# Performance work log

Measured on AMD Instinct MI355X. Metric: run time of the kernel, lower is better.

## Reference

```python
"""Hybrid decoder trunk: DEPTH layers, each with four parallel causal token mixers plus a squared-ReLU MLP.

Each layer: h = RMSNorm(x); one combined projection of h gives q/k/v for four mixers
(stick-breaking attention, dilated sliding-window attention, forgetting attention,
differential attention), FoX forget logits and per-branch gate logits. Every branch output
(256 wide) is projected to D_MODEL, the branches are merged by per-channel sigmoid gates, and
one output projection is added to the residual. Then x += W_down relu(W_up RMSNorm(x))^2.
A final RMSNorm is applied. Input x: (BATCH, SEQ, D_MODEL) float32. Output: same shape.
"""
import math
import jax, jax.numpy as jnp
from jax import lax
import numpy as np

D_MODEL = 1024
BATCH = 8
SEQ = 2048
DEPTH = 2

HEAD_DIM = 64
BLOCK_Q = 128
N_SB_HEADS = 4
DIL_PATTERNS = ((128, 1), (512, 4), (2048, 16))
N_DIL_GROUPS = len(DIL_PATTERNS)
N_DIL_HEADS = 4
N_FOX_HEADS = 4
N_DIFF_HEADS = 4
DIFF_QK_DIM = HEAD_DIM // 2
N_BRANCH = 4
BRANCH_WIDTH = 4 * HEAD_DIM
D_FF = 4 * D_MODEL
RMS_EPS = 1e-6
N_ALIBI = N_DIL_GROUPS * N_DIL_HEADS + N_DIFF_HEADS

SB_W = N_SB_HEADS * HEAD_DIM
DIL_W = N_DIL_GROUPS * N_DIL_HEADS * HEAD_DIM
FOX_W = N_FOX_HEADS * HEAD_DIM
DIFF_QK_W = N_DIFF_HEADS * 2 * DIFF_QK_DIM
DIFF_V_W = N_DIFF_HEADS * HEAD_DIM
GATE_W = N_BRANCH * D_MODEL
SPLIT_SIZES = (SB_W,) * 3 + (DIL_W,) * 3 + (FOX_W,) * 3 + (N_FOX_HEADS,) + (DIFF_QK_W, DIFF_QK_W, DIFF_V_W) + (GATE_W,)
D_IN = sum(SPLIT_SIZES)
SPLIT_OFFSETS = tuple(sum(SPLIT_SIZES[:i + 1]) for i in range(len(SPLIT_SIZES) - 1))


def rms_norm(x, g):
    xf = x.astype(jnp.float32)
    y = xf * lax.rsqrt(jnp.mean(xf * xf, axis=-1, keepdims=True) + RMS_EPS)
    return (y * g.astype(jnp.float32)).astype(x.dtype)


def alibi_slopes():
    return jnp.asarray(2.0 ** (-8.0 * np.arange(1, N_ALIBI + 1) / N_ALIBI), dtype=jnp.float32)


def _stick_breaking(q_blk, k, v, dist):
    z = jnp.einsum('bqhd,bshd->bhqs', q_blk, k).astype(jnp.float32) * (HEAD_DIM ** -0.5)
    strict = dist > 0
    log_keep = jnp.where(strict, jax.nn.log_sigmoid(-z), 0.0)
    log_between = lax.cumsum(log_keep, axis=3, reverse=True) - log_keep
    a = jnp.where(strict, jnp.exp(jax.nn.log_sigmoid(z) + log_between), 0.0)
    return jnp.einsum('bhqs,bshd->bqhd', a.astype(v.dtype), v)


def _dilated(q_blk, k, v, t_idx, slopes):
    outs, lses = [], []
    for g, (window, dil) in enumerate(DIL_PATTERNS):
        dists = dil * jnp.arange(window // dil + 1)
        idx = t_idx[:, None] - dists[None, :]
        valid = idx >= 0
        idx = jnp.maximum(idx, 0)
        kg = jnp.take(k[:, :, g], idx, axis=1)
        vg = jnp.take(v[:, :, g], idx, axis=1)
        s = jnp.einsum('bqhd,bqnhd->bhqn', q_blk[:, :, g], kg).astype(jnp.float32) * (HEAD_DIM ** -0.5)
        s = s - slopes[g][:, None, None] * dists.astype(jnp.float32)
        s = jnp.where(valid, s, -jnp.inf)
        lse = jax.nn.logsumexp(s, axis=-1)
        p = jnp.exp(s - lse[..., None])
        outs.append(jnp.einsum('bhqn,bqnhd->bqhd', p.astype(v.dtype), vg))
        lses.append(lse)
    alpha = jax.nn.softmax(jnp.stack(lses, axis=0), axis=0)
    alpha = jnp.transpose(alpha, (0, 1, 3, 2))[..., None]
    return jnp.sum(alpha.astype(v.dtype) * jnp.stack(outs, axis=0), axis=0)


def _forgetting(q_blk, k, v, cum_blk, cum, dist):
    s = jnp.einsum('bqhd,bshd->bhqs', q_blk, k).astype(jnp.float32) * (HEAD_DIM ** -0.5)
    s = s + jnp.transpose(cum_blk, (0, 2, 1))[..., None] - jnp.transpose(cum, (0, 2, 1))[:, :, None, :]
    p = jax.nn.softmax(jnp.where(dist >= 0, s, -jnp.inf), axis=-1)
    return jnp.einsum('bhqs,bshd->bqhd', p.astype(v.dtype), v)


def _differential(q_blk, k, v, dist, slopes, lam):
    s = jnp.einsum('bqhcd,bshcd->bchqs', q_blk, k).astype(jnp.float32) * (DIFF_QK_DIM ** -0.5)
    s = s - slopes[:, None, None] * dist.astype(jnp.float32)
    p = jax.nn.softmax(jnp.where(dist >= 0, s, -jnp.inf), axis=-1)
    w = p[:, 0] - lam * p[:, 1]
    return jnp.einsum('bhqs,bshd->bqhd', w.astype(v.dtype), v)


def _token_mixers(h, w_in, b_forget, lam, diff_g, diff_out_scale, slopes_dil, slopes_diff):
    bsz, seq, _ = h.shape
    proj = h @ w_in
    (qa, ka, va, qb, kb, vb, qc, kc, vc, f_logit, qd, kd, vd, gate_logit) = jnp.split(proj, SPLIT_OFFSETS, axis=-1)
    qa, ka, va = (a.reshape(bsz, seq, N_SB_HEADS, HEAD_DIM) for a in (qa, ka, va))
    qb, kb, vb = (a.reshape(bsz, seq, N_DIL_GROUPS, N_DIL_HEADS, HEAD_DIM) for a in (qb, kb, vb))
    qc, kc, vc = (a.reshape(bsz, seq, N_FOX_HEADS, HEAD_DIM) for a in (qc, kc, vc))
    qd, kd = (a.reshape(bsz, seq, N_DIFF_HEADS, 2, DIFF_QK_DIM) for a in (qd, kd))
    vd = vd.reshape(bsz, seq, N_DIFF_HEADS, HEAD_DIM)
    log_f = jax.nn.log_sigmoid(f_logit.astype(jnp.float32) + b_forget.astype(jnp.float32))
    cum = jnp.cumsum(log_f, axis=1)
    s_idx = jnp.arange(seq)

    def block(q0):
        t_idx = q0 + jnp.arange(BLOCK_Q)
        dist = t_idx[:, None] - s_idx[None, :]
        sl = lambda a: lax.dynamic_slice_in_dim(a, q0, BLOCK_Q, axis=1)
        return (_stick_breaking(sl(qa), ka, va, dist),
                _dilated(sl(qb), kb, vb, t_idx, slopes_dil),
                _forgetting(sl(qc), kc, vc, sl(cum), cum, dist),
                _differential(sl(qd), kd, vd, dist, slopes_diff, lam))

    o_a, o_b, o_c, o_d = lax.map(block, jnp.arange(seq // BLOCK_Q) * BLOCK_Q)
    unblock = lambda o: jnp.moveaxis(o, 0, 1).reshape(bsz, seq, o.shape[3], o.shape[4])
    o_d = rms_norm(unblock(o_d), diff_g) * diff_out_scale
    ys = jnp.stack([unblock(o_a), unblock(o_b), unblock(o_c), o_d], axis=2)
    return ys.reshape(bsz, seq, N_BRANCH, BRANCH_WIDTH), gate_logit


def setup_inputs(seed: int = 0) -> dict:
    key = jax.random.key(seed)
    ks = jax.random.split(key, 16)
    nrm = lambda k, shape, scale: jax.random.normal(k, shape, jnp.float32) * scale
    return {
        'x': nrm(ks[0], (BATCH, SEQ, D_MODEL), 1.0),
        'mix_norm_g': 1.0 + nrm(ks[1], (DEPTH, D_MODEL), 0.05),
        'w_in': nrm(ks[2], (DEPTH, D_MODEL, D_IN), D_MODEL ** -0.5),
        'b_forget': jax.random.uniform(ks[3], (DEPTH, N_FOX_HEADS), jnp.float32, 1.0, 4.0),
        'lambda_q1': nrm(ks[4], (DEPTH, DIFF_QK_DIM), 0.1),
        'lambda_k1': nrm(ks[5], (DEPTH, DIFF_QK_DIM), 0.1),
        'lambda_q2': nrm(ks[6], (DEPTH, DIFF_QK_DIM), 0.1),
        'lambda_k2': nrm(ks[7], (DEPTH, DIFF_QK_DIM), 0.1),
        'diff_norm_g': 1.0 + nrm(ks[8], (DEPTH, HEAD_DIM), 0.05),
        'w_branch': nrm(ks[9], (DEPTH, N_BRANCH, BRANCH_WIDTH, D_MODEL), BRANCH_WIDTH ** -0.5),
        'w_out': nrm(ks[10], (DEPTH, D_MODEL, D_MODEL), D_MODEL ** -0.5),
        'mlp_norm_g': 1.0 + nrm(ks[11], (DEPTH, D_MODEL), 0.05),
        'w_up': nrm(ks[12], (DEPTH, D_MODEL, D_FF), D_MODEL ** -0.5),
        'w_down': nrm(ks[13], (DEPTH, D_FF, D_MODEL), D_FF ** -0.5),
        'final_norm_g': 1.0 + nrm(ks[14], (D_MODEL,), 0.05),
    }


def reference(x, mix_norm_g, w_in, b_forget, lambda_q1, lambda_k1, lambda_q2, lambda_k2, diff_norm_g, w_branch, w_out, mlp_norm_g, w_up, w_down, final_norm_g):
    bsz, seq, _ = x.shape
    slopes = alibi_slopes()
    n0, n1 = N_DIL_HEADS, N_DIL_HEADS + N_DIFF_HEADS
    slopes_dil = jnp.stack([slopes[:n0], slopes[n1:n1 + N_DIL_HEADS], slopes[n1 + N_DIL_HEADS:]], axis=0)
    slopes_diff = slopes[n0:n1]
    for l in range(DEPTH):
        lambda_init = 0.8 - 0.6 * math.exp(-0.3 * l)
        lam = (jnp.exp(jnp.sum(lambda_q1[l].astype(jnp.float32) * lambda_k1[l].astype(jnp.float32)))
               - jnp.exp(jnp.sum(lambda_q2[l].astype(jnp.float32) * lambda_k2[l].astype(jnp.float32))) + lambda_init)
        h = rms_norm(x, mix_norm_g[l])
        ys, gate_logit = _token_mixers(h, w_in[l], b_forget[l], lam, diff_norm_g[l], 1.0 - lambda_init, slopes_dil, slopes_diff)
        branch = jnp.einsum('bsnc,ncd->bsnd', ys, w_branch[l])
        gates = jax.nn.sigmoid(gate_logit.reshape(bsz, seq, N_BRANCH, D_MODEL))
        x = x + jnp.sum(gates * branch, axis=2) @ w_out[l]
        h = rms_norm(x, mlp_norm_g[l])
        x = x + jnp.square(jax.nn.relu(h @ w_up[l])) @ w_down[l]
    return rms_norm(x, final_norm_g)
```

## Files before the change

kernel.hip:

```cpp
#include <hip/hip_runtime.h>
#include <hip/hip_cooperative_groups.h>
#include <cstdio>
#include <cstdint>
namespace cg = cooperative_groups;

#define LAS __attribute__((address_space(3)))
typedef unsigned short bf16_t;
typedef short bf16x8 __attribute__((ext_vector_type(8)));
typedef float f32x4 __attribute__((ext_vector_type(4)));
typedef float f32x16 __attribute__((ext_vector_type(16)));
typedef unsigned u32x4 __attribute__((ext_vector_type(4)));
typedef unsigned u32x2 __attribute__((ext_vector_type(2)));
typedef float f32x2_t __attribute__((ext_vector_type(2)));
typedef __bf16 bf16x2_t __attribute__((ext_vector_type(2)));

constexpr int DM = 1024, BATCH = 8, SEQ = 2048, DEPTH = 2, TOK = BATCH * SEQ, DFF = 4096, DIN = 8708;
constexpr int HT = TOK / 2;
constexpr int NPROJ = 35 * 256;
constexpr int LDQK = 12 * 256;
constexpr float LOG2E = 1.4426950408889634f, LN2 = 0.6931471805599453f;
constexpr float RMS_EPS = 1e-6f;

constexpr size_t MiB = 1u << 20;
constexpr size_t WS_CTL = 0, CTL_BYTES = 65536;
constexpr int CW_BAR = 4096;
constexpr size_t WS_SSQ = 1 * MiB;
constexpr size_t WS_WIN = 2 * MiB;
constexpr size_t WS_WUP = WS_WIN, WS_WDN = WS_WIN + 8 * MiB;
constexpr size_t WS_WB = 20 * MiB;
constexpr size_t WS_WOUT = 24 * MiB;
constexpr size_t WS_XB = 26 * MiB;
constexpr size_t WS_MERGED = 58 * MiB;
constexpr size_t WS_YS = 90 * MiB;
constexpr size_t WS_DILO = 106 * MiB;
constexpr size_t WS_LSE = 118 * MiB;
constexpr size_t WS_LSE2 = 118 * MiB + 512 * 1024;
constexpr size_t WS_FL = 119 * MiB + 512 * 1024;
constexpr size_t WS_QK = 120 * MiB;
constexpr size_t WS_VT = 168 * MiB;
constexpr size_t WS_GATE = 192 * MiB;
constexpr size_t WS_HMLP = 120 * MiB;
constexpr size_t WS_END = 256 * MiB;

constexpr int LDS_BYTES = 147456;
constexpr int NWAVES = 8;

__device__ __forceinline__ unsigned cvtpk(float lo, float hi) { f32x2_t v = {lo, hi}; bf16x2_t b = __builtin_convertvector(v, bf16x2_t); return __builtin_bit_cast(unsigned, b); }
__device__ __forceinline__ float bflo(unsigned w) { return __uint_as_float(w << 16); }
__device__ __forceinline__ float bfhi(unsigned w) { return __uint_as_float(w & 0xffff0000u); }
__device__ __forceinline__ float ex2(float x) { return __builtin_amdgcn_exp2f(x); }
__device__ __forceinline__ float lg2(float x) { return __builtin_amdgcn_logf(x); }
__device__ __forceinline__ float x32_sum(float v) { auto r = __builtin_amdgcn_permlane32_swap(__float_as_uint(v), __float_as_uint(v), false, false); return __uint_as_float(r[0]) + __uint_as_float(r[1]); }
__device__ __forceinline__ float x32_max(float v) { auto r = __builtin_amdgcn_permlane32_swap(__float_as_uint(v), __float_as_uint(v), false, false); return fmaxf(__uint_as_float(r[0]), __uint_as_float(r[1])); }
__device__ __forceinline__ float x32_partner(float v, int hi) { auto r = __builtin_amdgcn_permlane32_swap(__float_as_uint(v), __float_as_uint(v), false, false); return hi ? __uint_as_float(r[0]) : __uint_as_float(r[1]); }
template <int X> __device__ __forceinline__ float swz_xor(float v) { return __uint_as_float((unsigned)__builtin_amdgcn_ds_swizzle((int)__float_as_uint(v), (X << 10) | 0x1f)); }
__device__ __forceinline__ float x16_sum(float v) { return v + swz_xor<16>(v); }
__device__ __forceinline__ float wave_sum(float v) { v += swz_xor<1>(v); v += swz_xor<2>(v); v += swz_xor<4>(v); v += swz_xor<8>(v); v += swz_xor<16>(v); return x32_sum(v); }

namespace pg8 {
constexpr int BM = 256, BK = 64, HALF = 128, HTB = HALF * BK * 2, STAGE_BYTES = 8 * HTB, NXCD = 8, WGM = 8;
__host__ __device__ __forceinline__ int lds_byte(int r, int c) { const int st = (r >> 4) * 2 + (c >> 5), rr = r & 15, cc = c & 31, ob = rr * 64 + cc * 2; return st * 1024 + (ob ^ (((ob >> 9) & 1) << 5)); }
// ... 102 lines not shown
#undef PG8_SB
#undef PG8_STAGE
#undef PG8_LDA
#undef PG8_LDB
#undef PG8_MMA
#undef PG8_WAIT_V
#undef PG8_WAIT_L
#undef PG8_BAR
#undef PG8_SCHED
#undef PG8_UA
#undef PG8_UB
}

__device__ __forceinline__ float row_rstd(const float* ssq, int row, int fq) {
    const f32x4 a = *(const f32x4*)(ssq + (size_t)row * 16 + 4 * fq);
    float s = (a[0] + a[1]) + (a[2] + a[3]);
    s = x16_sum(s); s = x32_sum(s);
    return __builtin_amdgcn_rsqf(s * (1.0f / DM) + RMS_EPS);
}
__device__ __forceinline__ int pos16(int o) { return 8 * ((o >> 2) & 1) + 4 * (o >> 3) + (o & 3); }

struct EpiProj {
    static constexpr bool PERM = true;
    const float* ssq; int row_base; bf16_t* QK; bf16_t* VT; float* FL; bf16_t* GATE;
    __device__ __forceinline__ void operator()(const f32x4 (&acc)[2][2][4][2], const Unit& u, int wr, int wc, int fr, int fq) const {
        const int pn = u.pn;
        const int lrow0 = u.pm * BM + wr * 64 + fr;
        float rs[2][4];
#pragma unroll
        for (int ai = 0; ai < 2; ++ai)
#pragma unroll
            for (int m = 0; m < 4; ++m) rs[ai][m] = row_rstd(ssq, row_base + lrow0 + ai * HALF + m * 16, fq);
        const int cin = wc * 32 + 8 * fq;
        if (pn >= 19) {
#pragma unroll
            for (int ai = 0; ai < 2; ++ai)
#pragma unroll
                for (int m = 0; m < 4; ++m) { const int lrow = lrow0 + ai * HALF + m * 16; const float s = rs[ai][m];
#pragma unroll
                    for (int bj = 0; bj < 2; ++bj) { const f32x4 v0 = acc[ai][bj][m][0] * s, v1 = acc[ai][bj][m][1] * s;
                        u32x4 w; w.x = cvtpk(v0[0], v0[1]); w.y = cvtpk(v0[2], v0[3]); w.z = cvtpk(v1[0], v1[1]); w.w = cvtpk(v1[2], v1[3]);
                        *(u32x4*)(GATE + (size_t)lrow * 4096 + (pn - 19) * 256 + bj * HALF + cin) = w; } }
        } else if (pn == 18) {
            if (wc == 0 && fq == 0) {
#pragma unroll
                for (int ai = 0; ai < 2; ++ai)
#pragma unroll
                    for (int m = 0; m < 4; ++m) { const int lrow = lrow0 + ai * HALF + m * 16; *(f32x4*)(FL + (size_t)lrow * 4) = acc[ai][0][m][0] * rs[ai][m]; }
            }
        } else if (pn == 2 || (pn >= 9 && pn <= 11) || pn == 14 || pn == 17) {
            int vhb, rsh;
            if (pn == 2) { vhb = 0; rsh = 0; } else if (pn == 14) { vhb = 16; rsh = 0; } else if (pn == 17) { vhb = 20; rsh = 0; } else { const int gI = pn - 9; vhb = 4 + 4 * gI; rsh = 2 * gI; }
            const int slsh = 11 - rsh, rmask = (1 << rsh) - 1;
#pragma unroll
            for (int ai = 0; ai < 2; ++ai)
#pragma unroll
                for (int m = 0; m < 4; ++m) { const int lrow = lrow0 + ai * HALF + m * 16; const float s = rs[ai][m];
                    const int bl = lrow >> 11, t = lrow & (SEQ - 1); int p = ((t & rmask) << slsh) + (t >> rsh); p = (p & ~15) | pos16(p & 15);
                    bf16_t* base = VT + (size_t)bl * 24 * 64 * SEQ + p;
#pragma unroll
                    for (int bj = 0; bj < 2; ++bj) { const int c0 = bj * HALF + cin; bf16_t* bp = base + (size_t)(vhb * 64 + c0) * SEQ;
                        const f32x4 v0 = acc[ai][bj][m][0] * s, v1 = acc[ai][bj][m][1] * s;
                        const unsigned w0 = cvtpk(v0[0], v0[1]), w1 = cvtpk(v0[2], v0[3]), w2 = cvtpk(v1[0], v1[1]), w3 = cvtpk(v1[2], v1[3]);
                        bp[0 * SEQ] = (bf16_t)(w0 & 0xffff); bp[1 * SEQ] = (bf16_t)(w0 >> 16); bp[2 * SEQ] = (bf16_t)(w1 & 0xffff); bp[3 * SEQ] = (bf16_t)(w1 >> 16);
                        bp[4 * SEQ] = (bf16_t)(w2 & 0xffff); bp[5 * SEQ] = (bf16_t)(w2 >> 16); bp[6 * SEQ] = (bf16_t)(w3 & 0xffff); bp[7 * SEQ] = (bf16_t)(w3 >> 16); } }
        } else {
            int slot, rsh = 0;
            if (pn <= 1) slot = pn; else if (pn <= 8) { slot = pn - 1; const int gI = (pn - 3) % 3; rsh = 2 * gI; } else if (pn <= 13) slot = pn - 4; else slot = pn - 5;
            const int slsh = 11 - rsh, rmask = (1 << rsh) - 1;
#pragma unroll
            for (int ai = 0; ai < 2; ++ai)
#pragma unroll
                for (int m = 0; m < 4; ++m) { const int lrow = lrow0 + ai * HALF + m * 16; const float s = rs[ai][m];
                    const int bl = lrow >> 11, t = lrow & (SEQ - 1); const int prow = bl * SEQ + ((t & rmask) << slsh) + (t >> rsh);
#pragma unroll
                    for (int bj = 0; bj < 2; ++bj) { const f32x4 v0 = acc[ai][bj][m][0] * s, v1 = acc[ai][bj][m][1] * s;
                        u32x4 w; w.x = cvtpk(v0[0], v0[1]); w.y = cvtpk(v0[2], v0[3]); w.z = cvtpk(v1[0], v1[1]); w.w = cvtpk(v1[2], v1[3]);
                        *(u32x4*)(QK + (size_t)prow * LDQK + slot * 256 + bj * HALF + cin) = w; } }
        }
    }
};

struct EpiBranch {
    static constexpr bool PERM = true;
    const bf16_t* GATE; bf16_t* MERGED; int row_base;
    __device__ __forceinline__ static float sg(float g) { return __builtin_amdgcn_rcpf(1.0f + ex2(-g * LOG2E)); }
    __device__ __forceinline__ static u32x4 mix(const u32x4 ga, const u32x4 gb, const u32x4 ow, const f32x4 a0, const f32x4 a1, const f32x4 b0, const f32x4 b1) {
        const float o0 = sg(bflo(ga.x)) * a0[0] + sg(bflo(gb.x)) * b0[0] + bflo(ow.x), o1 = sg(bfhi(ga.x)) * a0[1] + sg(bfhi(gb.x)) * b0[1] + bfhi(ow.x);
        const float o2 = sg(bflo(ga.y)) * a0[2] + sg(bflo(gb.y)) * b0[2] + bflo(ow.y), o3 = sg(bfhi(ga.y)) * a0[3] + sg(bfhi(gb.y)) * b0[3] + bfhi(ow.y);
        const float o4 = sg(bflo(ga.z)) * a1[0] + sg(bflo(gb.z)) * b1[0] + bflo(ow.z), o5 = sg(bfhi(ga.z)) * a1[1] + sg(bfhi(gb.z)) * b1[1] + bfhi(ow.z);
        const float o6 = sg(bflo(ga.w)) * a1[2] + sg(bflo(gb.w)) * b1[2] + bflo(ow.w), o7 = sg(bfhi(ga.w)) * a1[3] + sg(bfhi(gb.w)) * b1[3] + bfhi(ow.w);
        u32x4 w; w.x = cvtpk(o0, o1); w.y = cvtpk(o2, o3); w.z = cvtpk(o4, o5); w.w = cvtpk(o6, o7); return w;
    }
    __device__ __forceinline__ void operator()(const f32x4 (&acc)[2][2][4][2], const Unit& u, int wr, int wc, int fr, int fq) const {
        const int p = u.aux; const int lrow0 = u.pm * BM + wr * 64 + fr; const int d0 = u.pn * 128 + wc * 32 + 8 * fq;
        const bf16_t* gbase = GATE + (size_t)lrow0 * 4096 + (2 * p) * 1024 + d0; bf16_t* mbase = MERGED + (size_t)(row_base + lrow0) * DM + d0;
        const u32x4 zero = {0u, 0u, 0u, 0u};
#pragma unroll
        for (int ai = 0; ai < 2; ++ai)
#pragma unroll
            for (int mp = 0; mp < 2; ++mp) {
// ... 92 lines not shown
    const int c = lane & 7, bj = n & 1, pair = n >> 1;
    const u32x4 zero = {0u, 0u, 0u, 0u};
#pragma unroll
    for (int j = 0; j < 4; ++j) { const int nn = (lane >> 3) + 8 * j; const LAS float* sp = scr + (8 * c) * 33 + nn; const int d = n0 + nn;
        u32x4 o; o.x = cvtpk(sp[0 * 33], sp[1 * 33]); o.y = cvtpk(sp[2 * 33], sp[3 * 33]); o.z = cvtpk(sp[4 * 33], sp[5 * 33]); o.w = cvtpk(sp[6 * 33], sp[7 * 33]);
        bf16_t* row = WBP + ((size_t)((pair * 8 + (d >> 7)) * 256 + bj * 128 + (d & 127))) * 512 + k0 + 8 * c;
        *(u32x4*)(row + 256 * bj) = o; *(u32x4*)(row + 256 * (1 - bj)) = zero; }
    asm volatile("s_waitcnt lgkmcnt(0)" ::: "memory");
}

#define MFMA32(a, b, c) __builtin_amdgcn_mfma_f32_32x32x16_bf16((a), (b), (c), 0, 0, 0)
__device__ __forceinline__ bf16x8 ld16(const bf16_t* p) { return *(const bf16x8*)p; }
__device__ __forceinline__ bf16x8 pack8(const f32x16& s, int b) { u32x4 w; w.x = cvtpk(s[b], s[b + 1]); w.y = cvtpk(s[b + 2], s[b + 3]); w.z = cvtpk(s[b + 4], s[b + 5]); w.w = cvtpk(s[b + 6], s[b + 7]); return __builtin_bit_cast(bf16x8, w); }
__device__ __forceinline__ int crow(int r, int hi) { return (r & 3) + 8 * (r >> 2) + 4 * hi; }
__device__ __forceinline__ void store_o(bf16_t* orow, const f32x16& o0, const f32x16& o1, int hi) {
#pragma unroll
    for (int g = 0; g < 4; ++g) {
        u32x2 a; a.x = cvtpk(o0[4 * g], o0[4 * g + 1]); a.y = cvtpk(o0[4 * g + 2], o0[4 * g + 3]); *(u32x2*)(orow + 8 * g + 4 * hi) = a;
        u32x2 b; b.x = cvtpk(o1[4 * g], o1[4 * g + 1]); b.y = cvtpk(o1[4 * g + 2], o1[4 * g + 3]); *(u32x2*)(orow + 32 + 8 * g + 4 * hi) = b; }
}

struct KFrag { bf16x8 k[4]; };
struct VFrag { bf16x8 v[4]; };
__device__ __forceinline__ void k_load(KFrag& f, const bf16_t* Ks, int kb, int r32, int hi) {
    const bf16_t* kp = Ks + (size_t)(kb * 32 + r32) * LDQK + hi * 8;
#pragma unroll
    for (int ds = 0; ds < 4; ++ds) f.k[ds] = ld16(kp + ds * 16);
}
__device__ __forceinline__ void v_load(VFrag& f, const bf16_t* VTs, int kb, int r32, int hi) {
    const bf16_t* vp = VTs + (size_t)r32 * SEQ + kb * 32 + hi * 8;
    f.v[0] = ld16(vp); f.v[1] = ld16(vp + 16); f.v[2] = ld16(vp + 32 * SEQ); f.v[3] = ld16(vp + 32 * SEQ + 16);
}
__device__ __forceinline__ void q_load(bf16x8 (&qf)[4], const bf16_t* Qs, int qb, int r32, int hi) {
    const bf16_t* qp = Qs + (size_t)(qb * 32 + r32) * LDQK + hi * 8;
#pragma unroll
    for (int ds = 0; ds < 4; ++ds) qf[ds] = ld16(qp + ds * 16);
}

template <int MODE, bool MASK, int NDS>
__device__ __forceinline__ void sm_step(const bf16x8 (&ck)[NDS], const bf16x8 (&qf)[NDS], const VFrag& cv, float slope2, const LAS float* cl, int kb, int d0,
                                        float& m, float& l, f32x16& o0, f32x16& o1, int hi) {
    constexpr float SC2 = ((MODE == 2) ? 0.17677669529663687f : 0.125f) * LOG2E;
    f32x16 s;
#pragma unroll
    for (int i = 0; i < 16; ++i) s[i] = 0.f;
#pragma unroll
    for (int ds = 0; ds < NDS; ++ds) s = MFMA32(ck[ds], qf[ds], s);
#define KC(r) (((r) & 3) + 8 * ((r) >> 2))
    int dh = d0 - 4 * hi; asm volatile("" : "+v"(dh));
    float sl = slope2; asm volatile("" : "+v"(sl));
    const LAS float* clk = cl + 33 * kb + 4 * hi; if (MODE == 0) asm volatile("" : "+v"(clk));
    const float base = (MODE == 0) ? 0.f : -sl * (float)dh;
#pragma unroll
    for (int r = 0; r < 16; ++r) {
// ... 6 lines not shown
#pragma unroll
    for (int r = 4; r < 16; r += 4) mt = fmaxf(mt, fmaxf(fmaxf(s[r], s[r + 1]), fmaxf(s[r + 2], s[r + 3])));
    mt = x32_max(mt + base);
    const float mn = fmaxf(m, mt), alpha = ex2(m - mn), c = mn - base;
    float ps = 0.f;
#pragma unroll
    for (int r = 0; r < 16; ++r) { const float p = ex2(s[r] - c); s[r] = p; ps += p; }
    l = l * alpha + ps; m = mn;
#pragma unroll
    for (int i = 0; i < 16; ++i) { o0[i] *= alpha; o1[i] *= alpha; }
    const bf16x8 pf0 = pack8(s, 0), pf1 = pack8(s, 8);
    o0 = MFMA32(cv.v[0], pf0, o0); o0 = MFMA32(cv.v[1], pf1, o0); o1 = MFMA32(cv.v[2], pf0, o1); o1 = MFMA32(cv.v[3], pf1, o1);
}
template <int MODE>
__device__ __forceinline__ void sm_unit(const bf16_t* Qs, const bf16_t* Ks, const bf16_t* VTs, int qb, int kb_hi, int kb_lo, float slope2, const LAS float* cl,
                                        f32x16& o0, f32x16& o1, float& m_out, float& l_out, int lane) {
    const int r32 = lane & 31, hi = lane >> 5;
    constexpr int NDS = (MODE == 2) ? 2 : 4;
    bf16x8 qf[NDS];
    { const bf16_t* qp = Qs + (size_t)(qb * 32 + r32) * LDQK + hi * 8;
#pragma unroll
      for (int ds = 0; ds < NDS; ++ds) qf[ds] = ld16(qp + ds * 16); }
    bf16x8 nk[NDS];
    { const bf16_t* kp = Ks + (size_t)(kb_hi * 32 + r32) * LDQK + hi * 8;
#pragma unroll
      for (int ds = 0; ds < NDS; ++ds) nk[ds] = ld16(kp + ds * 16); }
    float m = -INFINITY, l = 0.f;
#pragma unroll
    for (int i = 0; i < 16; ++i) { o0[i] = 0.f; o1[i] = 0.f; }
    for (int kb = kb_hi; kb >= kb_lo; --kb) {
        bf16x8 ck[NDS];
#pragma unroll
        for (int ds = 0; ds < NDS; ++ds) ck[ds] = nk[ds];
        VFrag cv; v_load(cv, VTs, kb, r32, hi);
        if (kb > kb_lo) { const bf16_t* kp = Ks + (size_t)((kb - 1) * 32 + r32) * LDQK + hi * 8;
#pragma unroll
            for (int ds = 0; ds < NDS; ++ds) nk[ds] = ld16(kp + ds * 16); }
        const int d0 = (qb - kb) * 32 + r32;
        const bool edge = (MODE == 1) ? (kb == qb || kb + 4 <= qb) : (kb == qb);
        if (edge) sm_step<MODE, true, NDS>(ck, qf, cv, slope2, cl, kb, d0, m, l, o0, o1, hi);
        else      sm_step<MODE, false, NDS>(ck, qf, cv, slope2, cl, kb, d0, m, l, o0, o1, hi);
    }
    l = x32_sum(l);
    m_out = m; l_out = l;
}

template <int MODE>
__device__ __forceinline__ void sm_unit64(const bf16_t* Qs, const bf16_t* Ks, const bf16_t* VTs, int Q, int kb_hi, int kb_lo, float slope2, const LAS float* cl,
                                          f32x16 (&o)[2][2], float (&m)[2], float (&l)[2], int lane) {
    const int r32 = lane & 31, hi = lane >> 5;
    constexpr int NDS = (MODE == 2) ? 2 : 4;
    bf16x8 qf[2][NDS];
#pragma unroll
    for (int i = 0; i < 2; ++i) { const bf16_t* qp = Qs + (size_t)((2 * Q + i) * 32 + r32) * LDQK + hi * 8;
#pragma unroll
        for (int ds = 0; ds < NDS; ++ds) qf[i][ds] = ld16(qp + ds * 16); }
    bf16x8 nk[NDS];
    { const bf16_t* kp = Ks + (size_t)(kb_hi * 32 + r32) * LDQK + hi * 8;
#pragma unroll
      for (int ds = 0; ds < NDS; ++ds) nk[ds] = ld16(kp + ds * 16); }
#pragma unroll
    for (int i = 0; i < 2; ++i) { m[i] = -INFINITY; l[i] = 0.f;
#pragma unroll
        for (int k = 0; k < 16; ++k) { o[i][0][k] = 0.f; o[i][1][k] = 0.f; } }
    for (int kb = kb_hi; kb >= kb_lo; --kb) {
        bf16x8 ck[NDS];
#pragma unroll
        for (int ds = 0; ds < NDS; ++ds) ck[ds] = nk[ds];
        VFrag cv; v_load(cv, VTs, kb, r32, hi);
        if (kb > kb_lo) { const bf16_t* kp = Ks + (size_t)((kb - 1) * 32 + r32) * LDQK + hi * 8;
#pragma unroll
            for (int ds = 0; ds < NDS; ++ds) nk[ds] = ld16(kp + ds * 16); }
#pragma unroll
        for (int i = 0; i < 2; ++i) {
            const int qbi = 2 * Q + i;
            if (kb <= qbi) {
                const int d0 = (qbi - kb) * 32 + r32;
                if (kb == qbi) sm_step<MODE, true, NDS>(ck, qf[i], cv, slope2, cl, kb, d0, m[i], l[i], o[i][0], o[i][1], hi);
                else           sm_step<MODE, false, NDS>(ck, qf[i], cv, slope2, cl, kb, d0, m[i], l[i], o[i][0], o[i][1], hi);
            }
        }
    }
    l[0] = x32_sum(l[0]); l[1] = x32_sum(l[1]);
}

__device__ __forceinline__ void sb_unit(const bf16_t* Qs, const bf16_t* Ks, const bf16_t* VTs, int qb, f32x16& o0, f32x16& o1, int lane) {
    const int r32 = lane & 31, hi = lane >> 5;
    constexpr float SC2 = 0.125f * LOG2E;
    bf16x8 qf[4]; q_load(qf, Qs, qb, r32, hi);
    KFrag nx; k_load(nx, Ks, qb, r32, hi);
    float R = 0.f;
#pragma unroll
    for (int i = 0; i < 16; ++i) { o0[i] = 0.f; o1[i] = 0.f; }
    for (int kb = qb; kb >= 0; --kb) {
        const KFrag cu = nx; VFrag cv; v_load(cv, VTs, kb, r32, hi);
        if (kb > 0) k_load(nx, Ks, kb - 1, r32, hi);
        f32x16 s;
#pragma unroll
        for (int i = 0; i < 16; ++i) s[i] = 0.f;
#pragma unroll
        for (int ds = 0; ds < 4; ++ds) s = MFMA32(cu.k[ds], qf[ds], s);
        float lk[16], ls[16];
        const int d0 = (qb - kb) * 32 + r32;
#pragma unroll
        for (int r = 0; r < 16; ++r) { const float z2 = s[r] * SC2; const float sp = fmaxf(z2, 0.f) + lg2(1.0f + ex2(-fabsf(z2))); const bool valid = crow(r, hi) < d0; lk[r] = valid ? -sp : 0.f; ls[r] = valid ? (z2 - sp) : -INFINITY; }
        float e[16], tq[4], pq[4];
#pragma unroll
        for (int g = 0; g < 4; ++g) { e[4 * g + 3] = 0.f; e[4 * g + 2] = lk[4 * g + 3]; e[4 * g + 1] = e[4 * g + 2] + lk[4 * g + 2]; e[4 * g] = e[4 * g + 1] + lk[4 * g + 1]; tq[g] = e[4 * g] + lk[4 * g]; }
#pragma unroll
        for (int g = 0; g < 4; ++g) pq[g] = x32_partner(tq[g], hi);
        float cs[4]; cs[3] = 0.f; cs[2] = tq[3] + pq[3]; cs[1] = cs[2] + (tq[2] + pq[2]); cs[0] = cs[1] + (tq[1] + pq[1]);
        const float total = cs[0] + (tq[0] + pq[0]);
#pragma unroll
        for (int g = 0; g < 4; ++g) { const float later = R + cs[g] + (hi == 0 ? pq[g] : 0.f);
#pragma unroll
            for (int i = 0; i < 4; ++i) s[4 * g + i] = ex2(ls[4 * g + i] + e[4 * g + i] + later); }
        R += total;
        const bf16x8 pf0 = pack8(s, 0), pf1 = pack8(s, 8);
        o0 = MFMA32(cv.v[0], pf0, o0); o0 = MFMA32(cv.v[1], pf1, o0); o1 = MFMA32(cv.v[2], pf0, o1); o1 = MFMA32(cv.v[3], pf1, o1);
// ... 113 lines not shown
    for (int layer = 0; layer < DEPTH; ++layer) {
        for (int rep = 0; rep < REP_CONV; ++rep) {
            PHASE_VARS();
            bf16_t* WIN = (bf16_t*)(ws + WS_WIN); bf16_t* WB = (bf16_t*)(ws + WS_WB); bf16_t* WOUT = (bf16_t*)(ws + WS_WOUT);
            const float* w_in = PP->w_in + (size_t)layer * DM * DIN; const float* mg = PP->mix_g + (size_t)layer * DM;
            const float* wb = PP->w_branch + (size_t)layer * 4 * 256 * DM; const float* wo = PP->w_out + (size_t)layer * DM * DM;
            constexpr int I_IN = (DM / 64) * (NPROJ / 32), I_B = (256 / 64) * (DM / 32), I_O = (DM / 64) * (DM / 32);
            for (int it = gw; it < I_IN + 4 * I_B + I_O; it += NGW) {
                int r = it;
                if (r < I_IN) { transpose_item<1>(w_in, DM, NPROJ, DIN, mg, WIN, scr, r, lane); continue; } r -= I_IN;
                if (r < 4 * I_B) { const int n = r / I_B; branch_item(wb + (size_t)n * 256 * DM, n, WB, scr, r % I_B, lane); continue; } r -= 4 * I_B;
                transpose_item<0>(wo, DM, DM, DM, nullptr, WOUT, scr, r, lane);
            }
        }
        if (layer == 0) grid.sync(); else GSYNC();

        for (int half = 0; half < 2; ++half) {
#ifndef NO_P1
            for (int rep = 0; rep < REP_P1; ++rep) {
                PHASE_VARS();
                const int rb = half * HT;
                pg8::Gemm g{(const bf16_t*)(ws + WS_XB) + (size_t)rb * DM, (const bf16_t*)(ws + WS_WIN), DM, DM, DM, 0, 0};
                pg8::StaticOrder S; S.init(HT, NPROJ, G, bx);
                pg8::EpiProj E{(const float*)(ws + WS_SSQ), rb, (bf16_t*)(ws + WS_QK), (bf16_t*)(ws + WS_VT), (float*)(ws + WS_FL), (bf16_t*)(ws + WS_GATE)};
                pg8::gemm_phase<pg8::EpiProj, pg8::StaticOrder, true>(lds, g, S, E);
            }
#endif
            GSYNC();
#ifndef NO_P2
            for (int rep = 0; rep < REP_P2; ++rep) {
                PHASE_VARS();
                unsigned* ctr = (unsigned*)(ws + WS_CTL) + 64 + 512 * (layer * 2 + half + 4 * rep);
                const int xq = bx & 7;
                ctr += 64 * xq;
                for (;;) {
                    int li = 0; if (lane == 0) li = (int)atomicAdd(ctr, 1u); li = __builtin_amdgcn_readfirstlane(li);
                    if (li >= 800) break;
                    int idx;
                    if (li < 288) { const int hl = li / 48, row = li - hl * 48; idx = row * 48 + (xq + 8 * hl); }
                    else if (li < 416) { const int i = li - 288; idx = 2304 + ((63 - (i & 63)) << 4) + (xq + 8 * (i >> 6)); }
                    else { const int i = li - 416; idx = 3328 + (xq + 8 * (i >> 6)) * 64 + (i & 63); }
                    int lane_u = lane; asm volatile("" : "+v"(lane_u));
                    const int lane = lane_u, r32 = lane & 31, hi = lane >> 5;
                    KParamsPtr PU = OPQ_PP(); unsigned char* wsu = PU->ws;
                    bf16_t* YS = (bf16_t*)(wsu + WS_YS); bf16_t* DILO = (bf16_t*)(wsu + WS_DILO); float* LSE = (float*)(wsu + WS_LSE); const float* FL = (const float*)(wsu + WS_FL);
                    const bf16_t* QK = (const bf16_t*)(wsu + WS_QK); const bf16_t* VT = (const bf16_t*)(wsu + WS_VT);
                    if (idx < 2304) {
                        const int j = idx / 48, e = idx - j * 48, type3 = e >> 4, bh = e & 15, b = bh >> 2, h = bh & 3;
                        int Q, chunk; if (j < 32) { Q = 31 - (j >> 1); chunk = j & 1; } else { Q = 47 - j; chunk = 0; }
                        int kb_lo = 0, kb_hi = 2 * Q + 1;
                        if (Q >= 16) { if (chunk == 0) kb_hi = Q; else kb_lo = Q + 1; }
                        const size_t rowb = (size_t)b * SEQ;
                        bf16_t* SCRB = (bf16_t*)(wsu + WS_MERGED) + (size_t)(half * HT) * DM;
                        float* LSE2 = (float*)(wsu + WS_LSE2);
                        f32x16 o[2][2]; float m[2], l[2]; int slot;
                        if (type3 == 2) {
                            LAS float* cl = scr;
                            const float bf = PP->b_forget[layer * 4 + h];
                            float run = 0.f;
                            if (lane <= kb_hi) {
                                const float* fp = FL + (rowb + 32 * lane) * 4 + h;
#pragma unroll 8
                                for (int i = 0; i < 32; ++i) { const float y = fp[4 * i] + bf; const float lf = fminf(y, 0.f) - __logf(1.0f + __expf(-fabsf(y))); run += lf; cl[33 * lane + i] = run; }
                            }
                            float incl = run;
#pragma unroll
                            for (int o_ = 1; o_ < 64; o_ <<= 1) { const float tt = __uint_as_float((unsigned)__builtin_amdgcn_ds_bpermute((lane - o_) << 2, (int)__float_as_uint(incl))); if (lane >= o_) incl += tt; }
                            const float excl = incl - run;
                            if (lane <= kb_hi) {
#pragma unroll 8
                                for (int i = 0; i < 32; ++i) cl[33 * lane + i] = -(cl[33 * lane + i] + excl) * LOG2E;
                            }
                            asm volatile("s_waitcnt lgkmcnt(0)" ::: "memory");
                            sm_unit64<0>(QK + rowb * LDQK + 8 * 256 + h * 64, QK + rowb * LDQK + 9 * 256 + h * 64, VT + ((size_t)(b * 24 + 16 + h) * 64) * SEQ, Q, kb_hi, kb_lo, 0.f, cl, o, m, l, lane);
                            asm volatile("s_waitcnt lgkmcnt(0)" ::: "memory");
                            slot = chunk;
                        } else {
                            const float slope = exp2f(-8.0f * (float)(5 + h) / 16.0f);
                            sm_unit64<2>(QK + rowb * LDQK + 10 * 256 + h * 64 + type3 * 32, QK + rowb * LDQK + 11 * 256 + h * 64 + type3 * 32, VT + ((size_t)(b * 24 + 20 + h) * 64) * SEQ, Q, kb_hi, kb_lo, slope * LOG2E, nullptr, o, m, l, lane);
                            slot = 2 + 2 * type3 + chunk;
                        }
#pragma unroll
                        for (int i = 0; i < 2; ++i) {
                            const int t = (2 * Q + i) * 32 + r32;
                            bf16_t* dst;
                            if (type3 == 2) dst = chunk ? SCRB + (rowb + t) * 256 + h * 64 : YS + (rowb + t) * DM + 512 + h * 64;
                            else dst = (type3 == 0 && chunk == 0) ? YS + (rowb + t) * DM + 768 + h * 64 : SCRB + (size_t)(2 * type3 + chunk) * HT * 256 + (rowb + t) * 256 + h * 64;
                            const float inv = 1.0f / l[i];
#pragma unroll
                            for (int k = 0; k < 16; ++k) { o[i][0][k] *= inv; o[i][1][k] *= inv; }
                            store_o(dst, o[i][0], o[i][1], hi);
                            if (hi == 0) LSE2[(rowb + t) * 24 + h * 6 + slot] = m[i] + lg2(l[i]);
                        }
                    } else if (idx < 3328) {
                        const int i1 = idx - 2304, qb = 63 - (i1 >> 4), bh = i1 & 15, b = bh >> 2, h = bh & 3;
                        const size_t rowb = (size_t)b * SEQ; const int t = qb * 32 + r32;
                        f32x16 o0, o1;
                        sb_unit(QK + rowb * LDQK + 0 * 256 + h * 64, QK + rowb * LDQK + 1 * 256 + h * 64, VT + ((size_t)(b * 24 + h) * 64) * SEQ, qb, o0, o1, lane);
                        store_o(YS + (rowb + t) * DM + 0 * 256 + h * 64, o0, o1, hi);
                    } else {
                        const int i2 = idx - 3328, j = i2 & 63, gh = (i2 >> 6) % 12, b = i2 / 768, gI = gh >> 2, h = gh & 3;
                        const int rsh = 2 * gI, r = 1 << rsh, sl = SEQ >> rsh, nubsh = 6 - rsh, rho = j >> nubsh, ub = j & ((1 << nubsh) - 1);
                        const int sidx = (gI == 0) ? h : (gI == 1 ? 8 + h : 12 + h);
                        const float slope = exp2f(-8.0f * (float)(sidx + 1) / 16.0f);
                        const size_t rowb = (size_t)b * SEQ + (size_t)rho * sl;
                        f32x16 o0, o1; float m, l;
                        const int kb_lo = (ub - 4 > 0) ? ub - 4 : 0;
                        sm_unit<1>(QK + rowb * LDQK + (2 + gI) * 256 + h * 64, QK + rowb * LDQK + (5 + gI) * 256 + h * 64,
                                   VT + ((size_t)(b * 24 + 4 + 4 * gI + h) * 64) * SEQ + (size_t)rho * sl, ub, ub, kb_lo, slope * (float)r * LOG2E, nullptr, o0, o1, m, l, lane);
                        const float inv = 1.0f / l;
#pragma unroll
                        for (int i = 0; i < 16; ++i) { o0[i] *= inv; o1[i] *= inv; }
                        const int u = ub * 32 + r32; const size_t tok = (size_t)b * SEQ + (size_t)u * r + rho;
                        store_o(DILO + tok * 768 + gI * 256 + h * 64, o0, o1, hi);
                        if (hi == 0) LSE[tok * 12 + gI * 4 + h] = (m + lg2(l)) * LN2;
                    }
                }
            }
#endif
            GSYNC();
            {
                PHASE_VARS();
                const float lam_init = (layer == 0) ? 0.2f : 0.35550906759093115f;
                float lam;
                { const float a = (lane < 32) ? PP->lq1[layer * 32 + lane] * PP->lk1[layer * 32 + lane] : 0.f, b = (lane < 32) ? PP->lq2[layer * 32 + lane] * PP->lk2[layer * 32 + lane] : 0.f;
                  lam = __expf(wave_sum(a)) - __expf(wave_sum(b)) + lam_init; }
                bf16_t* YS = (bf16_t*)(ws + WS_YS); const bf16_t* DILO = (const bf16_t*)(ws + WS_DILO); const float* LSE = (const float*)(ws + WS_LSE);
                const bf16_t* SCRB = (const bf16_t*)(ws + WS_MERGED) + (size_t)(half * HT) * DM; const float* LSE2 = (const float*)(ws + WS_LSE2);
                const int h = lane >> 4, dq = (lane & 15) * 4;
                const f32x4 dgv = *(const f32x4*)(PP->diff_g + layer * 64 + dq);
                for (int row = gw; row < HT; row += NGW) {
                    const bool split = ((row & (SEQ - 1)) >> 5) >= 32;
// ... 130 lines not shown
```

Measured before the change: 2.125 ms.

## Store K and V in fragment-ordered tiles for contiguous attention loads

The projection epilogue now writes K into a separate buffer and V into the existing V buffer, both in per-head blocks of 32 keys laid out in MFMA fragment order, so each lane loads a contiguous 16 bytes at lane*8. Before, K rows were strided by the QK row pitch and V was transposed with a SEQ stride. The Q buffer pitch is halved because K no longer shares it. The paired 64-row attention unit also gets a fast path that skips per-subblock edge checks for fully interior key blocks. The cost is more complex epilogue address math and scattered 2-byte V stores.

Measured after the change: 2.041 ms. -4.0%, faster.

```diff
diff --git a/kernel.hip b/kernel.hip
--- a/kernel.hip
+++ b/kernel.hip
@@ -17,7 +17,8 @@
 constexpr int DM = 1024, BATCH = 8, SEQ = 2048, DEPTH = 2, TOK = BATCH * SEQ, DFF = 4096, DIN = 8708;
 constexpr int HT = TOK / 2;
 constexpr int NPROJ = 35 * 256;
-constexpr int LDQK = 12 * 256;
+constexpr int LDQK = 6 * 256;
+constexpr int HSEQ = SEQ * 64;
 constexpr float LOG2E = 1.4426950408889634f, LN2 = 0.6931471805599453f;
 constexpr float RMS_EPS = 1e-6f;
 
@@ -37,6 +38,7 @@
 constexpr size_t WS_LSE2 = 118 * MiB + 512 * 1024;
 constexpr size_t WS_FL = 119 * MiB + 512 * 1024;
 constexpr size_t WS_QK = 120 * MiB;
+constexpr size_t WS_KF = 144 * MiB;
 constexpr size_t WS_VT = 168 * MiB;
 constexpr size_t WS_GATE = 192 * MiB;
 constexpr size_t WS_HMLP = 120 * MiB;
@@ -185,7 +187,7 @@
 
 struct EpiProj {
     static constexpr bool PERM = true;
-    const float* ssq; int row_base; bf16_t* QK; bf16_t* VT; float* FL; bf16_t* GATE;
+    const float* ssq; int row_base; bf16_t* QK; bf16_t* KF; bf16_t* VT; float* FL; bf16_t* GATE;
     __device__ __forceinline__ void operator()(const f32x4 (&acc)[2][2][4][2], const Unit& u, int wr, int wc, int fr, int fq) const {
         const int pn = u.pn;
         const int lrow0 = u.pm * BM + wr * 64 + fr;
@@ -220,26 +222,32 @@
 #pragma unroll
                 for (int m = 0; m < 4; ++m) { const int lrow = lrow0 + ai * HALF + m * 16; const float s = rs[ai][m];
                     const int bl = lrow >> 11, t = lrow & (SEQ - 1); int p = ((t & rmask) << slsh) + (t >> rsh); p = (p & ~15) | pos16(p & 15);
-                    bf16_t* base = VT + (size_t)bl * 24 * 64 * SEQ + p;
-#pragma unroll
-                    for (int bj = 0; bj < 2; ++bj) { const int c0 = bj * HALF + cin; bf16_t* bp = base + (size_t)(vhb * 64 + c0) * SEQ;
+                    const int kb = p >> 5, q = p & 31;
+                    bf16_t* base = VT + (size_t)(bl * 24 + vhb) * HSEQ + (size_t)kb * 2048 + (q >> 4) * 512 + ((q >> 3) & 1) * 256 + (q & 7);
+#pragma unroll
+                    for (int bj = 0; bj < 2; ++bj) { const int c0 = bj * HALF + cin;
+                        bf16_t* bp = base + (size_t)(c0 >> 6) * HSEQ + ((c0 >> 5) & 1) * 1024 + (c0 & 31) * 8;
                         const f32x4 v0 = acc[ai][bj][m][0] * s, v1 = acc[ai][bj][m][1] * s;
                         const unsigned w0 = cvtpk(v0[0], v0[1]), w1 = cvtpk(v0[2], v0[3]), w2 = cvtpk(v1[0], v1[1]), w3 = cvtpk(v1[2], v1[3]);
-                        bp[0 * SEQ] = (bf16_t)(w0 & 0xffff); bp[1 * SEQ] = (bf16_t)(w0 >> 16); bp[2 * SEQ] = (bf16_t)(w1 & 0xffff); bp[3 * SEQ] = (bf16_t)(w1 >> 16);
-                        bp[4 * SEQ] = (bf16_t)(w2 & 0xffff); bp[5 * SEQ] = (bf16_t)(w2 >> 16); bp[6 * SEQ] = (bf16_t)(w3 & 0xffff); bp[7 * SEQ] = (bf16_t)(w3 >> 16); } }
+                        bp[0 * 8] = (bf16_t)(w0 & 0xffff); bp[1 * 8] = (bf16_t)(w0 >> 16); bp[2 * 8] = (bf16_t)(w1 & 0xffff); bp[3 * 8] = (bf16_t)(w1 >> 16);
+                        bp[4 * 8] = (bf16_t)(w2 & 0xffff); bp[5 * 8] = (bf16_t)(w2 >> 16); bp[6 * 8] = (bf16_t)(w3 & 0xffff); bp[7 * 8] = (bf16_t)(w3 >> 16); } }
         } else {
-            int slot, rsh = 0;
-            if (pn <= 1) slot = pn; else if (pn <= 8) { slot = pn - 1; const int gI = (pn - 3) % 3; rsh = 2 * gI; } else if (pn <= 13) slot = pn - 4; else slot = pn - 5;
+            const bool isK = (pn == 1) || (pn >= 6 && pn <= 8) || pn == 13 || pn == 16;
+            int slot = 0, khb = 0, rsh = 0;
+            if (pn <= 1) { slot = 0; khb = 0; } else if (pn <= 8) { const int gI = (pn - 3) % 3; rsh = 2 * gI; slot = 1 + gI; khb = 4 + 4 * gI; } else if (pn <= 13) { slot = 4; khb = 16; } else { slot = 5; khb = 20; }
             const int slsh = 11 - rsh, rmask = (1 << rsh) - 1;
 #pragma unroll
             for (int ai = 0; ai < 2; ++ai)
 #pragma unroll
                 for (int m = 0; m < 4; ++m) { const int lrow = lrow0 + ai * HALF + m * 16; const float s = rs[ai][m];
-                    const int bl = lrow >> 11, t = lrow & (SEQ - 1); const int prow = bl * SEQ + ((t & rmask) << slsh) + (t >> rsh);
+                    const int bl = lrow >> 11, t = lrow & (SEQ - 1); const int p = ((t & rmask) << slsh) + (t >> rsh);
 #pragma unroll
                     for (int bj = 0; bj < 2; ++bj) { const f32x4 v0 = acc[ai][bj][m][0] * s, v1 = acc[ai][bj][m][1] * s;
                         u32x4 w; w.x = cvtpk(v0[0], v0[1]); w.y = cvtpk(v0[2], v0[3]); w.z = cvtpk(v1[0], v1[1]); w.w = cvtpk(v1[2], v1[3]);
-                        *(u32x4*)(QK + (size_t)prow * LDQK + slot * 256 + bj * HALF + cin) = w; } }
+                        const int c0 = bj * HALF + cin;
+                        if (isK) { const int dcol = c0 & 63;
+                            *(u32x4*)(KF + (size_t)(bl * 24 + khb + (c0 >> 6)) * HSEQ + (size_t)(p >> 5) * 2048 + (dcol >> 4) * 512 + (((dcol >> 3) & 1) * 32 + (p & 31)) * 8) = w; }
+                        else *(u32x4*)(QK + (size_t)(bl * SEQ + p) * LDQK + slot * 256 + c0) = w; } }
         }
     }
 };
@@ -378,14 +386,14 @@
 
 struct KFrag { bf16x8 k[4]; };
 struct VFrag { bf16x8 v[4]; };
-__device__ __forceinline__ void k_load(KFrag& f, const bf16_t* Ks, int kb, int r32, int hi) {
-    const bf16_t* kp = Ks + (size_t)(kb * 32 + r32) * LDQK + hi * 8;
-#pragma unroll
-    for (int ds = 0; ds < 4; ++ds) f.k[ds] = ld16(kp + ds * 16);
-}
-__device__ __forceinline__ void v_load(VFrag& f, const bf16_t* VTs, int kb, int r32, int hi) {
-    const bf16_t* vp = VTs + (size_t)r32 * SEQ + kb * 32 + hi * 8;
-    f.v[0] = ld16(vp); f.v[1] = ld16(vp + 16); f.v[2] = ld16(vp + 32 * SEQ); f.v[3] = ld16(vp + 32 * SEQ + 16);
+__device__ __forceinline__ void k_load(KFrag& f, const bf16_t* Kh, int kb, int lane) {
+    const bf16_t* kp = Kh + (size_t)kb * 2048 + lane * 8;
+#pragma unroll
+    for (int ds = 0; ds < 4; ++ds) f.k[ds] = ld16(kp + ds * 512);
+}
+__device__ __forceinline__ void v_load(VFrag& f, const bf16_t* Vh, int kb, int lane) {
+    const bf16_t* vp = Vh + (size_t)kb * 2048 + lane * 8;
+    f.v[0] = ld16(vp); f.v[1] = ld16(vp + 512); f.v[2] = ld16(vp + 1024); f.v[3] = ld16(vp + 1536);
 }
 __device__ __forceinline__ void q_load(bf16x8 (&qf)[4], const bf16_t* Qs, int qb, int r32, int hi) {
     const bf16_t* qp = Qs + (size_t)(qb * 32 + r32) * LDQK + hi * 8;
@@ -438,9 +446,9 @@
 #pragma unroll
       for (int ds = 0; ds < NDS; ++ds) qf[ds] = ld16(qp + ds * 16); }
     bf16x8 nk[NDS];
-    { const bf16_t* kp = Ks + (size_t)(kb_hi * 32 + r32) * LDQK + hi * 8;
-#pragma unroll
-      for (int ds = 0; ds < NDS; ++ds) nk[ds] = ld16(kp + ds * 16); }
+    { const bf16_t* kp = Ks + (size_t)kb_hi * 2048 + lane * 8;
+#pragma unroll
+      for (int ds = 0; ds < NDS; ++ds) nk[ds] = ld16(kp + ds * 512); }
     float m = -INFINITY, l = 0.f;
 #pragma unroll
     for (int i = 0; i < 16; ++i) { o0[i] = 0.f; o1[i] = 0.f; }
@@ -448,10 +456,10 @@
         bf16x8 ck[NDS];
 #pragma unroll
         for (int ds = 0; ds < NDS; ++ds) ck[ds] = nk[ds];
-        VFrag cv; v_load(cv, VTs, kb, r32, hi);
-        if (kb > kb_lo) { const bf16_t* kp = Ks + (size_t)((kb - 1) * 32 + r32) * LDQK + hi * 8;
-#pragma unroll
-            for (int ds = 0; ds < NDS; ++ds) nk[ds] = ld16(kp + ds * 16); }
+        VFrag cv; v_load(cv, VTs, kb, lane);
+        if (kb > kb_lo) { const bf16_t* kp = Ks + (size_t)(kb - 1) * 2048 + lane * 8;
+#pragma unroll
+            for (int ds = 0; ds < NDS; ++ds) nk[ds] = ld16(kp + ds * 512); }
         const int d0 = (qb - kb) * 32 + r32;
         const bool edge = (MODE == 1) ? (kb == qb || kb + 4 <= qb) : (kb == qb);
         if (edge) sm_step<MODE, true, NDS>(ck, qf, cv, slope2, cl, kb, d0, m, l, o0, o1, hi);
@@ -472,9 +480,9 @@
 #pragma unroll
         for (int ds = 0; ds < NDS; ++ds) qf[i][ds] = ld16(qp + ds * 16); }
     bf16x8 nk[NDS];
-    { const bf16_t* kp = Ks + (size_t)(kb_hi * 32 + r32) * LDQK + hi * 8;
-#pragma unroll
-      for (int ds = 0; ds < NDS; ++ds) nk[ds] = ld16(kp + ds * 16); }
+    { const bf16_t* kp = Ks + (size_t)kb_hi * 2048 + lane * 8;
+#pragma unroll
+      for (int ds = 0; ds < NDS; ++ds) nk[ds] = ld16(kp + ds * 512); }
 #pragma unroll
     for (int i = 0; i < 2; ++i) { m[i] = -INFINITY; l[i] = 0.f;
 #pragma unroll
@@ -483,17 +491,23 @@
         bf16x8 ck[NDS];
 #pragma unroll
         for (int ds = 0; ds < NDS; ++ds) ck[ds] = nk[ds];
-        VFrag cv; v_load(cv, VTs, kb, r32, hi);
-        if (kb > kb_lo) { const bf16_t* kp = Ks + (size_t)((kb - 1) * 32 + r32) * LDQK + hi * 8;
-#pragma unroll
-            for (int ds = 0; ds < NDS; ++ds) nk[ds] = ld16(kp + ds * 16); }
-#pragma unroll
-        for (int i = 0; i < 2; ++i) {
-            const int qbi = 2 * Q + i;
-            if (kb <= qbi) {
-                const int d0 = (qbi - kb) * 32 + r32;
-                if (kb == qbi) sm_step<MODE, true, NDS>(ck, qf[i], cv, slope2, cl, kb, d0, m[i], l[i], o[i][0], o[i][1], hi);
-                else           sm_step<MODE, false, NDS>(ck, qf[i], cv, slope2, cl, kb, d0, m[i], l[i], o[i][0], o[i][1], hi);
+        VFrag cv; v_load(cv, VTs, kb, lane);
+        if (kb > kb_lo) { const bf16_t* kp = Ks + (size_t)(kb - 1) * 2048 + lane * 8;
+#pragma unroll
+            for (int ds = 0; ds < NDS; ++ds) nk[ds] = ld16(kp + ds * 512); }
+        if (kb < 2 * Q) {
+            const int d00 = (2 * Q - kb) * 32 + r32;
+            sm_step<MODE, false, NDS>(ck, qf[0], cv, slope2, cl, kb, d00, m[0], l[0], o[0][0], o[0][1], hi);
+            sm_step<MODE, false, NDS>(ck, qf[1], cv, slope2, cl, kb, d00 + 32, m[1], l[1], o[1][0], o[1][1], hi);
+        } else {
+#pragma unroll
+            for (int i = 0; i < 2; ++i) {
+                const int qbi = 2 * Q + i;
+                if (kb <= qbi) {
+                    const int d0 = (qbi - kb) * 32 + r32;
+                    if (kb == qbi) sm_step<MODE, true, NDS>(ck, qf[i], cv, slope2, cl, kb, d0, m[i], l[i], o[i][0], o[i][1], hi);
+                    else           sm_step<MODE, false, NDS>(ck, qf[i], cv, slope2, cl, kb, d0, m[i], l[i], o[i][0], o[i][1], hi);
+                }
             }
         }
     }
@@ -504,13 +518,13 @@
     const int r32 = lane & 31, hi = lane >> 5;
     constexpr float SC2 = 0.125f * LOG2E;
     bf16x8 qf[4]; q_load(qf, Qs, qb, r32, hi);
-    KFrag nx; k_load(nx, Ks, qb, r32, hi);
+    KFrag nx; k_load(nx, Ks, qb, lane);
     float R = 0.f;
 #pragma unroll
     for (int i = 0; i < 16; ++i) { o0[i] = 0.f; o1[i] = 0.f; }
     for (int kb = qb; kb >= 0; --kb) {
-        const KFrag cu = nx; VFrag cv; v_load(cv, VTs, kb, r32, hi);
-        if (kb > 0) k_load(nx, Ks, kb - 1, r32, hi);
+        const KFrag cu = nx; VFrag cv; v_load(cv, VTs, kb, lane);
+        if (kb > 0) k_load(nx, Ks, kb - 1, lane);
         f32x16 s;
 #pragma unroll
         for (int i = 0; i < 16; ++i) s[i] = 0.f;
@@ -670,7 +684,7 @@
                 const int rb = half * HT;
                 pg8::Gemm g{(const bf16_t*)(ws + WS_XB) + (size_t)rb * DM, (const bf16_t*)(ws + WS_WIN), DM, DM, DM, 0, 0};
                 pg8::StaticOrder S; S.init(HT, NPROJ, G, bx);
-                pg8::EpiProj E{(const float*)(ws + WS_SSQ), rb, (bf16_t*)(ws + WS_QK), (bf16_t*)(ws + WS_VT), (float*)(ws + WS_FL), (bf16_t*)(ws + WS_GATE)};
+                pg8::EpiProj E{(const float*)(ws + WS_SSQ), rb, (bf16_t*)(ws + WS_QK), (bf16_t*)(ws + WS_KF), (bf16_t*)(ws + WS_VT), (float*)(ws + WS_FL), (bf16_t*)(ws + WS_GATE)};
                 pg8::gemm_phase<pg8::EpiProj, pg8::StaticOrder, true>(lds, g, S, E);
             }
 #endif
@@ -692,7 +706,7 @@
                     const int lane = lane_u, r32 = lane & 31, hi = lane >> 5;
                     KParamsPtr PU = OPQ_PP(); unsigned char* wsu = PU->ws;
                     bf16_t* YS = (bf16_t*)(wsu + WS_YS); bf16_t* DILO = (bf16_t*)(wsu + WS_DILO); float* LSE = (float*)(wsu + WS_LSE); const float* FL = (const float*)(wsu + WS_FL);
-                    const bf16_t* QK = (const bf16_t*)(wsu + WS_QK); const bf16_t* VT = (const bf16_t*)(wsu + WS_VT);
+                    const bf16_t* QK = (const bf16_t*)(wsu + WS_QK); const bf16_t* KF = (const bf16_t*)(wsu + WS_KF); const bf16_t* VT = (const bf16_t*)(wsu + WS_VT);
                     if (idx < 2304) {
                         const int j = idx / 48, e = idx - j * 48, type3 = e >> 4, bh = e & 15, b = bh >> 2, h = bh & 3;
                         int Q, chunk; if (j < 32) { Q = 31 - (j >> 1); chunk = j & 1; } else { Q = 47 - j; chunk = 0; }
@@ -720,12 +734,12 @@
                                 for (int i = 0; i < 32; ++i) cl[33 * lane + i] = -(cl[33 * lane + i] + excl) * LOG2E;
                             }
                             asm volatile("s_waitcnt lgkmcnt(0)" ::: "memory");
-                            sm_unit64<0>(QK + rowb * LDQK + 8 * 256 + h * 64, QK + rowb * LDQK + 9 * 256 + h * 64, VT + ((size_t)(b * 24 + 16 + h) * 64) * SEQ, Q, kb_hi, kb_lo, 0.f, cl, o, m, l, lane);
+                            sm_unit64<0>(QK + rowb * LDQK + 4 * 256 + h * 64, KF + (size_t)(b * 24 + 16 + h) * HSEQ, VT + (size_t)(b * 24 + 16 + h) * HSEQ, Q, kb_hi, kb_lo, 0.f, cl, o, m, l, lane);
                             asm volatile("s_waitcnt lgkmcnt(0)" ::: "memory");
                             slot = chunk;
                         } else {
                             const float slope = exp2f(-8.0f * (float)(5 + h) / 16.0f);
-                            sm_unit64<2>(QK + rowb * LDQK + 10 * 256 + h * 64 + type3 * 32, QK + rowb * LDQK + 11 * 256 + h * 64 + type3 * 32, VT + ((size_t)(b * 24 + 20 + h) * 64) * SEQ, Q, kb_hi, kb_lo, slope * LOG2E, nullptr, o, m, l, lane);
+                            sm_unit64<2>(QK + rowb * LDQK + 5 * 256 + h * 64 + type3 * 32, KF + (size_t)(b * 24 + 20 + h) * HSEQ + type3 * 1024, VT + (size_t)(b * 24 + 20 + h) * HSEQ, Q, kb_hi, kb_lo, slope * LOG2E, nullptr, o, m, l, lane);
                             slot = 2 + 2 * type3 + chunk;
                         }
 #pragma unroll
@@ -744,7 +758,7 @@
                         const int i1 = idx - 2304, qb = 63 - (i1 >> 4), bh = i1 & 15, b = bh >> 2, h = bh & 3;
                         const size_t rowb = (size_t)b * SEQ; const int t = qb * 32 + r32;
                         f32x16 o0, o1;
-                        sb_unit(QK + rowb * LDQK + 0 * 256 + h * 64, QK + rowb * LDQK + 1 * 256 + h * 64, VT + ((size_t)(b * 24 + h) * 64) * SEQ, qb, o0, o1, lane);
+                        sb_unit(QK + rowb * LDQK + 0 * 256 + h * 64, KF + (size_t)(b * 24 + h) * HSEQ, VT + (size_t)(b * 24 + h) * HSEQ, qb, o0, o1, lane);
                         store_o(YS + (rowb + t) * DM + 0 * 256 + h * 64, o0, o1, hi);
                     } else {
                         const int i2 = idx - 3328, j = i2 & 63, gh = (i2 >> 6) % 12, b = i2 / 768, gI = gh >> 2, h = gh & 3;
@@ -754,8 +768,8 @@
                         const size_t rowb = (size_t)b * SEQ + (size_t)rho * sl;
                         f32x16 o0, o1; float m, l;
                         const int kb_lo = (ub - 4 > 0) ? ub - 4 : 0;
-                        sm_unit<1>(QK + rowb * LDQK + (2 + gI) * 256 + h * 64, QK + rowb * LDQK + (5 + gI) * 256 + h * 64,
-                                   VT + ((size_t)(b * 24 + 4 + 4 * gI + h) * 64) * SEQ + (size_t)rho * sl, ub, ub, kb_lo, slope * (float)r * LOG2E, nullptr, o0, o1, m, l, lane);
+                        sm_unit<1>(QK + rowb * LDQK + (1 + gI) * 256 + h * 64, KF + (size_t)(b * 24 + 4 + 4 * gI + h) * HSEQ + (size_t)rho * sl * 64,
+                                   VT + (size_t)(b * 24 + 4 + 4 * gI + h) * HSEQ + (size_t)rho * sl * 64, ub, ub, kb_lo, slope * (float)r * LOG2E, nullptr, o0, o1, m, l, lane);
                         const float inv = 1.0f / l;
 #pragma unroll
                         for (int i = 0; i < 16; ++i) { o0[i] *= inv; o1[i] *= inv; }
```
